# Kernel optimization log

Measured on AMD Instinct MI355X. Metric: run time of the kernel, lower is better.

Reference implementation:

```python
"""Two layers of a hybrid streaming encoder trunk (Hymba-style parallel head groups:
forgetting-attention heads + RG-LRU channel groups, then a squared-ReLU MLP), run for
two request groups that share every parameter array.

Inputs
  x_prompt   (BATCH, SEQ, D_MODEL)          first SEQ frames of BATCH new streams (positions 0..SEQ-1)
  x_sample   (DEC_BATCH, DEC_SEQ, D_MODEL)  next DEC_SEQ frames of DEC_BATCH running streams
  cache_k    (DEPTH, DEC_BATCH, PAST_LEN, N_HEADS, HEAD_DIM)  QK-normed keys of the past frames
  cache_v    (DEPTH, DEC_BATCH, PAST_LEN, N_HEADS, HEAD_DIM)  values of the past frames
  cache_logf (DEPTH, DEC_BATCH, PAST_LEN, N_HEADS)            per-row, per-head log forget value
  state_h    (DEPTH, DEC_BATCH, LRU_WIDTH)                    RG-LRU hidden state
  state_conv (DEPTH, DEC_BATCH, CONV_W - 1, LRU_WIDTH)        last conv input rows
  + weights (leading DEPTH axis).

Output tuple
  (y_prompt   (BATCH, SEQ, D_MODEL),
   y_sample   (DEC_BATCH, DEC_SEQ, D_MODEL),
   k_prompt   (DEPTH, BATCH, SEQ, N_HEADS, HEAD_DIM),
   v_prompt   (DEPTH, BATCH, SEQ, N_HEADS, HEAD_DIM),
   logf_prompt(DEPTH, BATCH, SEQ, N_HEADS),
   h_prompt   (DEPTH, BATCH, LRU_WIDTH),
   conv_prompt(DEPTH, BATCH, CONV_W - 1, LRU_WIDTH),
   k_sample   (DEPTH, DEC_BATCH, DEC_SEQ, N_HEADS, HEAD_DIM),
   v_sample   (DEPTH, DEC_BATCH, DEC_SEQ, N_HEADS, HEAD_DIM),
   logf_sample(DEPTH, DEC_BATCH, DEC_SEQ, N_HEADS),
   h_sample   (DEPTH, DEC_BATCH, LRU_WIDTH),
   conv_sample(DEPTH, DEC_BATCH, CONV_W - 1, LRU_WIDTH))
"""
import math
import jax, jax.numpy as jnp
from jax import lax

D_MODEL = 1024
BATCH = 32
SEQ = 2048
DEPTH = 2
DEC_BATCH = 32
DEC_SEQ = 16
PAST_LEN = 1024

N_HEADS = 8
HEAD_DIM = 64
ATTN_WIDTH = N_HEADS * HEAD_DIM
LRU_WIDTH = D_MODEL - ATTN_WIDTH
LRU_BLOCKS = 8
LRU_BLOCK_DIM = LRU_WIDTH // LRU_BLOCKS
CONV_W = 4
RGLRU_C = 8.0
D_FF = 4 * D_MODEL
Q_BLOCK = 128
EPS = 1e-6
ATTN_SCALE = 1.0 / math.sqrt(HEAD_DIM)
SPLITS = (ATTN_WIDTH, 2 * ATTN_WIDTH, 3 * ATTN_WIDTH, 3 * ATTN_WIDTH + N_HEADS,
          3 * ATTN_WIDTH + N_HEADS + LRU_WIDTH)
IN_WIDTH = 3 * ATTN_WIDTH + N_HEADS + 2 * LRU_WIDTH


def rms_norm(x, g):
    xf = x.astype(jnp.float32)
    y = xf * lax.rsqrt(jnp.mean(xf * xf, axis=-1, keepdims=True) + EPS)
    return (y * g).astype(x.dtype)


def fox_attend(q, k, v, cq, ck, q_pos, k_pos):
    """q (B,Tq,H,Dh), k/v (B,Tk,H,Dh), cq (B,Tq,H), ck (B,Tk,H) cumulative log-forget.
    logit[t,s] = q_t.k_s/sqrt(d) + c_t - c_s  (= sum_{s<j<=t} log f_j), for s <= t."""
    s = jnp.einsum('bqhd,bkhd->bhqk', q, k, preferred_element_type=jnp.float32) * ATTN_SCALE
    s = s + jnp.transpose(cq, (0, 2, 1))[:, :, :, None] - jnp.transpose(ck, (0, 2, 1))[:, :, None, :]
    mask = k_pos[None, :] <= q_pos[:, None]
    s = jnp.where(mask[None, None], s, -jnp.inf)
    p = jax.nn.softmax(s, axis=-1).astype(v.dtype)
    return jnp.einsum('bhqk,bkhd->bqhd', p, v)


def fox_prompt(q, k, v, logf):
    B, T, H, Dh = q.shape
    c = jnp.cumsum(logf, axis=1)
    nb = T // Q_BLOCK
    qb = jnp.transpose(q.reshape(B, nb, Q_BLOCK, H, Dh), (1, 0, 2, 3, 4))
    cqb = jnp.transpose(c.reshape(B, nb, Q_BLOCK, H), (1, 0, 2, 3))
    posb = jnp.arange(T, dtype=jnp.int32).reshape(nb, Q_BLOCK)
    kpos = jnp.arange(T, dtype=jnp.int32)

    def one_block(args):
        qi, cqi, pi = args
        return fox_attend(qi, k, v, cqi, c, pi, kpos)

    out = lax.map(one_block, (qb, cqb, posb))
    return jnp.transpose(out, (1, 0, 2, 3, 4)).reshape(B, T, H, Dh)


def fox_sample(q, k, v, logf, k_past, v_past, logf_past):
    P = k_past.shape[1]
    T = q.shape[1]
    k_all = jnp.concatenate([k_past.astype(k.dtype), k], axis=1)
    v_all = jnp.concatenate([v_past.astype(v.dtype), v], axis=1)
    c_all = jnp.cumsum(jnp.concatenate([logf_past.astype(jnp.float32), logf], axis=1), axis=1)
    q_pos = P + jnp.arange(T, dtype=jnp.int32)
    k_pos = jnp.arange(P + T, dtype=jnp.int32)
    return fox_attend(q, k_all, v_all, c_all[:, P:], c_all, q_pos, k_pos)


def causal_conv(x, buf, w, b):
    """x (B,T,W), buf (B,CONV_W-1,W) previous input rows, w (CONV_W,W), b (W,)."""
    T = x.shape[1]
    xp = jnp.concatenate([buf.astype(x.dtype), x], axis=1)
    y = sum(xp[:, j:j + T] * w[j] for j in range(CONV_W)) + b
    return y.astype(x.dtype), xp[:, -(CONV_W - 1):]


def rg_lru(x, h0, w_ga, b_ga, w_gx, b_gx, lam):
    """Real-gated linear recurrent unit. x (B,T,W), h0 (B,W)."""
    B, T, W = x.shape
    xb = x.reshape(B, T, LRU_BLOCKS, LRU_BLOCK_DIM)
    r = jax.nn.sigmoid((jnp.einsum('btnc,ncd->btnd', xb, w_ga).reshape(B, T, W) + b_ga).astype(jnp.float32))
    i = jax.nn.sigmoid((jnp.einsum('btnc,ncd->btnd', xb, w_gx).reshape(B, T, W) + b_gx).astype(jnp.float32))
    log_a = -RGLRU_C * r * jax.nn.softplus(-lam.astype(jnp.float32))
    a = jnp.exp(log_a)
    bterm = jnp.sqrt(-jnp.expm1(2.0 * log_a)) * (i * x.astype(jnp.float32))
    bterm = bterm.at[:, 0].add(a[:, 0] * h0.astype(jnp.float32))

    def combine(left, right):
        a1, b1 = left
        a2, b2 = right
        return a1 * a2, a2 * b1 + b2

    _, h = lax.associative_scan(combine, (a, bterm), axis=1)
    return h, h[:, -1]


def hybrid_layer(x, past, ln1, w_in, b_f, q_gain, k_gain, conv_w, conv_b, w_ga, b_ga,
                 w_gx, b_gx, lam, g_ao, g_lo, w_out, ln2, w_up, w_down):
    B, T, _ = x.shape
    h = rms_norm(x, ln1)
    proj = h @ w_in
    q, k, v, f, xr, yg = jnp.split(proj, SPLITS, axis=-1)
    q = rms_norm(q.reshape(B, T, N_HEADS, HEAD_DIM), q_gain)
    k = rms_norm(k.reshape(B, T, N_HEADS, HEAD_DIM), k_gain)
    v = v.reshape(B, T, N_HEADS, HEAD_DIM)
    logf = jax.nn.log_sigmoid((f + b_f).astype(jnp.float32))

    if past is None:
        attn = fox_prompt(q, k, v, logf)
        h0 = jnp.zeros((B, LRU_WIDTH), jnp.float32)
        conv_buf = jnp.zeros((B, CONV_W - 1, LRU_WIDTH), x.dtype)
    else:
        k_past, v_past, logf_past, h0, conv_buf = past
        attn = fox_sample(q, k, v, logf, k_past, v_past, logf_past)

    xc, new_conv = causal_conv(xr, conv_buf, conv_w, conv_b)
    hs, h_last = rg_lru(xc, h0, w_ga, b_ga, w_gx, b_gx, lam)
    lru_out = jax.nn.gelu(yg) * hs.astype(x.dtype)

    mixed = jnp.concatenate([rms_norm(attn.reshape(B, T, ATTN_WIDTH), g_ao),
                             rms_norm(lru_out, g_lo)], axis=-1)
    x = x + mixed @ w_out
    h2 = rms_norm(x, ln2)
    x = x + jnp.square(jax.nn.relu(h2 @ w_up)) @ w_down
    return x, (k, v, logf, h_last, new_conv)


def setup_inputs(seed: int = 0) -> dict:
    key = jax.random.key(seed)
    ks = jax.random.split(key, 32)
    f32 = jnp.float32
    nrm = lambda k, shape, s: jax.random.normal(k, shape, f32) * s
    u = jax.random.uniform(ks[14], (DEPTH, LRU_WIDTH), f32, 0.9, 0.999)
    return {
        "x_prompt": nrm(ks[0], (BATCH, SEQ, D_MODEL), 1.0),
        "x_sample": nrm(ks[1], (DEC_BATCH, DEC_SEQ, D_MODEL), 1.0),
        "cache_k": nrm(ks[2], (DEPTH, DEC_BATCH, PAST_LEN, N_HEADS, HEAD_DIM), 1.0),
        "cache_v": nrm(ks[3], (DEPTH, DEC_BATCH, PAST_LEN, N_HEADS, HEAD_DIM), 1.0),
        "cache_logf": jax.nn.log_sigmoid(3.0 + nrm(ks[4], (DEPTH, DEC_BATCH, PAST_LEN, N_HEADS), 1.0)),
        "state_h": nrm(ks[5], (DEPTH, DEC_BATCH, LRU_WIDTH), 0.5),
        "state_conv": nrm(ks[6], (DEPTH, DEC_BATCH, CONV_W - 1, LRU_WIDTH), 1.0),
        "ln1": 1.0 + nrm(ks[7], (DEPTH, D_MODEL), 0.02),
        "w_in": nrm(ks[8], (DEPTH, D_MODEL, IN_WIDTH), D_MODEL ** -0.5),
        "b_f": 3.0 + nrm(ks[9], (DEPTH, N_HEADS), 0.5),
        "q_gain": 1.0 + nrm(ks[10], (DEPTH, HEAD_DIM), 0.02),
        "k_gain": 1.0 + nrm(ks[11], (DEPTH, HEAD_DIM), 0.02),
        "conv_w": nrm(ks[12], (DEPTH, CONV_W, LRU_WIDTH), CONV_W ** -0.5),
        "conv_b": nrm(ks[13], (DEPTH, LRU_WIDTH), 0.02),
        "w_gate_a": nrm(ks[15], (DEPTH, LRU_BLOCKS, LRU_BLOCK_DIM, LRU_BLOCK_DIM), LRU_BLOCK_DIM ** -0.5),
        "b_gate_a": nrm(ks[16], (DEPTH, LRU_WIDTH), 0.1),
        "w_gate_x": nrm(ks[17], (DEPTH, LRU_BLOCKS, LRU_BLOCK_DIM, LRU_BLOCK_DIM), LRU_BLOCK_DIM ** -0.5),
        "b_gate_x": nrm(ks[18], (DEPTH, LRU_WIDTH), 0.1),
        "lru_lambda": jnp.log(u) - jnp.log1p(-u),
        "g_attn_out": 1.0 + nrm(ks[19], (DEPTH, ATTN_WIDTH), 0.02),
        "g_lru_out": 1.0 + nrm(ks[20], (DEPTH, LRU_WIDTH), 0.02),
        "w_out": nrm(ks[21], (DEPTH, D_MODEL, D_MODEL), D_MODEL ** -0.5),
        "ln2": 1.0 + nrm(ks[22], (DEPTH, D_MODEL), 0.02),
        "w_up": nrm(ks[23], (DEPTH, D_MODEL, D_FF), D_MODEL ** -0.5),
        "w_down": nrm(ks[24], (DEPTH, D_FF, D_MODEL), D_FF ** -0.5),
    }


def reference(x_prompt, x_sample, cache_k, cache_v, cache_logf, state_h, state_conv,
              ln1, w_in, b_f, q_gain, k_gain, conv_w, conv_b, w_gate_a, b_gate_a,
              w_gate_x, b_gate_x, lru_lambda, g_attn_out, g_lru_out, w_out, ln2, w_up, w_down):
    yp, ys = x_prompt, x_sample
    kp, vp, fp, hp, cp = [], [], [], [], []
    kss, vss, fss, hss, css = [], [], [], [], []
    for l in range(DEPTH):
        params = (ln1[l], w_in[l], b_f[l], q_gain[l], k_gain[l], conv_w[l], conv_b[l],
                  w_gate_a[l], b_gate_a[l], w_gate_x[l], b_gate_x[l], lru_lambda[l],
                  g_attn_out[l], g_lru_out[l], w_out[l], ln2[l], w_up[l], w_down[l])
        yp, (k1, v1, f1, h1, c1) = hybrid_layer(yp, None, *params)
        ys, (k2, v2, f2, h2, c2) = hybrid_layer(
            ys, (cache_k[l], cache_v[l], cache_logf[l], state_h[l], state_conv[l]), *params)
        kp.append(k1); vp.append(v1); fp.append(f1); hp.append(h1); cp.append(c1)
        kss.append(k2); vss.append(v2); fss.append(f2); hss.append(h2); css.append(c2)
    return (yp, ys,
            jnp.stack(kp), jnp.stack(vp), jnp.stack(fp), jnp.stack(hp), jnp.stack(cp),
            jnp.stack(kss), jnp.stack(vss), jnp.stack(fss), jnp.stack(hss), jnp.stack(css))
```

## Files before the change

kernel.hip:

```cpp
#include <hip/hip_runtime.h>
#include <hip/hip_cooperative_groups.h>
#include <hip/hip_bf16.h>
#include <cstdio>
#include <cstdint>
#include <cmath>
namespace cg = cooperative_groups;

constexpr int DM_ = 1024, NB_ = 32, T_ = 2048, DB_ = 32, DT_ = 16, PAST_ = 1024, NH_ = 8, HD_ = 64, AW_ = 512, LW_ = 512, FF_ = 4096, DEPTH_ = 2;
constexpr int MP_ = NB_ * T_;
constexpr int MS_ = DB_ * DT_;
constexpr int M_ = MP_ + MS_;
constexpr int NIN_ = 2816;
constexpr int INW_ = 2568;
constexpr float EPS_ = 1e-6f;
constexpr float LOG2E_ = 1.4426950408889634f;
constexpr float C2_ = 0.125f * 1.4426950408889634f;

namespace pg8 {
#define PG8_LAS __attribute__((address_space(3)))
typedef unsigned short bf16_t;
typedef short bf16x8 __attribute__((ext_vector_type(8)));
typedef float f32x4 __attribute__((ext_vector_type(4)));
typedef unsigned u32x4 __attribute__((ext_vector_type(4)));
constexpr int BM = 256, BK = 64, HALF = 128, HTB = HALF * BK * 2  , STAGE_BYTES = 8 * HTB, NXCD = 8, WGM = 8;
// ... 24 lines not shown
__device__ __forceinline__ float gelu_tanh(float x) {
    const float u = 0.7978845608028654f * (x + 0.044715f * x * x * x);
    const float e = __builtin_amdgcn_exp2f(-2.0f * 1.4426950408889634f * u);
    return x * __builtin_amdgcn_rcpf(1.0f + e);
}
__device__ __forceinline__ float log_sigmoid_f(float z) { return fminf(z, 0.f) - log1pf(__expf(-fabsf(z))); }

struct EpiIn {
    static constexpr bool PERM = true, AFTER_DRAIN = false;
    bf16_t* act; float* out; size_t slot; int l; const float *ss, *qg, *kg, *bfp;
    __device__ __forceinline__ void operator()(const f32x4 (&acc)[2][2][4][2], const Unit& u, int wr, int wc, int fr, int fq) const {
        const int kind = u.pn >> 1;
        const bool samp = u.pm >= (65536 / 256);
        const int colb = (u.pn & 1) * 256 + 64 * wc + 8 * fq;
        f32x4 g[2][2];
#pragma unroll
        for (int bj = 0; bj < 2; ++bj)
#pragma unroll
            for (int n = 0; n < 2; ++n) {
                g[bj][n] = (f32x4){1.f, 1.f, 1.f, 1.f};
                if (kind == 0) g[bj][n] = *(const f32x4*)(qg + 32 * bj + 8 * fq + 4 * n) * (0.125f * 1.4426950408889634f);
                if (kind == 1) g[bj][n] = *(const f32x4*)(kg + 32 * bj + 8 * fq + 4 * n);
            }
#pragma unroll
        for (int ai = 0; ai < 2; ++ai)
#pragma unroll
            for (int m = 0; m < 4; ++m) {
                const int row = u.pm * BM + ai * HALF + wr * 64 + m * 16 + fr;
                const float rs = 1.0f / sqrtf(ss[row] * (1.0f / 1024.0f) + 1e-6f);
                f32x4 v[2][2];
#pragma unroll
                for (int bj = 0; bj < 2; ++bj)
#pragma unroll
                    for (int n = 0; n < 2; ++n) v[bj][n] = acc[ai][bj][m][n] * rs;
                if (kind <= 1) {
                    float s = 0.f;
#pragma unroll
                    for (int bj = 0; bj < 2; ++bj)
#pragma unroll
                        for (int n = 0; n < 2; ++n) { const f32x4 x = v[bj][n]; s += (x[0] * x[0] + x[1] * x[1]) + (x[2] * x[2] + x[3] * x[3]); }
                    s += __shfl_xor(s, 16); s += __shfl_xor(s, 32);
                    const float inv = 1.0f / sqrtf(s * (1.0f / 64.0f) + 1e-6f);
#pragma unroll
                    for (int bj = 0; bj < 2; ++bj)
#pragma unroll
                        for (int n = 0; n < 2; ++n) v[bj][n] = v[bj][n] * inv * g[bj][n];
                }
                if (kind == 5) {
                    if (wc == 0 && fq == 0) {
                        float* lf = out + (samp ? (size_t)204079104 + (size_t)l * 4096 + (size_t)(row - 65536) * 8 : (size_t)201850880 + (size_t)l * 524288 + (size_t)row * 8);
#pragma unroll
                        for (int n = 0; n < 2; ++n) { const f32x4 b = *(const f32x4*)(bfp + 4 * n); f32x4 o;
#pragma unroll
                            for (int j = 0; j < 4; ++j) o[j] = log_sigmoid_f(v[0][n][j] + b[j]);
                            *(f32x4*)(lf + 4 * n) = o; }
                    }
                } else {
                    if (kind == 4) {
#pragma unroll
                        for (int bj = 0; bj < 2; ++bj)
#pragma unroll
                            for (int n = 0; n < 2; ++n)
#pragma unroll
                                for (int j = 0; j < 4; ++j) v[bj][n][j] = gelu_tanh(v[bj][n][j]);
                    }
// ... 1 lines not shown
#pragma unroll
                    for (int bj = 0; bj < 2; ++bj) { u32x4 w; w.x = cvt_pk_bf16(v[bj][0][0], v[bj][0][1]); w.y = cvt_pk_bf16(v[bj][0][2], v[bj][0][3]); w.z = cvt_pk_bf16(v[bj][1][0], v[bj][1][1]); w.w = cvt_pk_bf16(v[bj][1][2], v[bj][1][3]);
                        *(u32x4*)(rowp + 32 * bj) = w; }
                    if (kind == 1 || kind == 2) {
                        const size_t ob = samp ? (size_t)203030528 + (size_t)(kind - 1) * 524288 + (size_t)l * 262144 + (size_t)(row - 65536) * 512
                                               : (size_t)67633152 + (size_t)(kind - 1) * 67108864 + (size_t)l * 33554432 + (size_t)row * 512;
                        float* op = out + ob + colb;
#pragma unroll
                        for (int bj = 0; bj < 2; ++bj)
#pragma unroll
                            for (int n = 0; n < 2; ++n) *(f32x4*)(op + 32 * bj + 4 * n) = v[bj][n];
                    }
                }
            }
    }
};

struct EpiRes {
    static constexpr bool PERM = true, AFTER_DRAIN = false;
    const float* xin_p; const float* xin_s; float* yout; bf16_t* xb; float* ssacc; int wb;
    __device__ __forceinline__ void operator()(const f32x4 (&acc)[2][2][4][2], const Unit& u, int wr, int wc, int fr, int fq) const {
        const bool samp = u.pm >= (65536 / 256);
        const int col0 = u.pn * BM + wc * 32 + 8 * fq;
#pragma unroll
        for (int ai = 0; ai < 2; ++ai)
#pragma unroll
            for (int m = 0; m < 4; ++m) {
                const int row = u.pm * BM + ai * HALF + wr * 64 + m * 16 + fr;
                const float* xr_ = samp ? xin_s + (size_t)(row - 65536) * 1024 : xin_p + (size_t)row * 1024;
                float* yr = yout + (size_t)row * 1024;
                float s = 0.f;
#pragma unroll
                for (int bj = 0; bj < 2; ++bj) {
                    f32x4 x0 = *(const f32x4*)(xr_ + col0 + bj * HALF) + acc[ai][bj][m][0];
                    f32x4 x1 = *(const f32x4*)(xr_ + col0 + bj * HALF + 4) + acc[ai][bj][m][1];
                    *(f32x4*)(yr + col0 + bj * HALF) = x0; *(f32x4*)(yr + col0 + bj * HALF + 4) = x1;
                    if (wb) {
                        s += (x0[0] * x0[0] + x0[1] * x0[1]) + (x0[2] * x0[2] + x0[3] * x0[3]) + (x1[0] * x1[0] + x1[1] * x1[1]) + (x1[2] * x1[2] + x1[3] * x1[3]);
                        u32x4 w; w.x = cvt_pk_bf16(x0[0], x0[1]); w.y = cvt_pk_bf16(x0[2], x0[3]); w.z = cvt_pk_bf16(x1[0], x1[1]); w.w = cvt_pk_bf16(x1[2], x1[3]);
                        *(u32x4*)(xb + (size_t)row * 1024 + col0 + bj * HALF) = w;
                    }
                }
                if (wb) { s += __shfl_xor(s, 16); s += __shfl_xor(s, 32); if (fq == 0) atomicAdd(ssacc + row, s); }
            }
    }
};

struct EpiUp {
    static constexpr bool PERM = true, AFTER_DRAIN = false;
    bf16_t* H; const float* ss;
    __device__ __forceinline__ void operator()(const f32x4 (&acc)[2][2][4][2], const Unit& u, int wr, int wc, int fr, int fq) const {
        const int col0 = u.pn * BM + wc * 32 + 8 * fq;
#pragma unroll
        for (int ai = 0; ai < 2; ++ai)
#pragma unroll
            for (int m = 0; m < 4; ++m) {
                const int row = u.pm * BM + ai * HALF + wr * 64 + m * 16 + fr;
                const float rs = 1.0f / sqrtf(ss[row] * (1.0f / 1024.0f) + 1e-6f);
                bf16_t* hr = H + (size_t)row * 4096 + col0;
#pragma unroll
                for (int bj = 0; bj < 2; ++bj) {
                    f32x4 x0 = acc[ai][bj][m][0] * rs, x1 = acc[ai][bj][m][1] * rs;
#pragma unroll
                    for (int j = 0; j < 4; ++j) { const float a = fmaxf(x0[j], 0.f), b = fmaxf(x1[j], 0.f); x0[j] = a * a; x1[j] = b * b; }
                    u32x4 w; w.x = cvt_pk_bf16(x0[0], x0[1]); w.y = cvt_pk_bf16(x0[2], x0[3]); w.z = cvt_pk_bf16(x1[0], x1[1]); w.w = cvt_pk_bf16(x1[2], x1[3]);
                    *(u32x4*)(hr + bj * HALF) = w;
                }
            }
    }
};

template <class Epi, class Sched, bool ALIGN_EPI = false, bool SP2 = false, bool HEADPERM = false>
__device__ __forceinline__ void gemm_phase(PG8_LAS unsigned char* lds, const Gemm g, const Sched& S, const Epi& E) {
    int tid_l = threadIdx.x; asm volatile("" : "+v"(tid_l)); const int tid = tid_l, wid = __builtin_amdgcn_readfirstlane(tid >> 6), lane = tid & 63, wr = wid >> 2, wc = wid & 3, fr = lane & 15, fq = lane >> 4;
    const int K = g.K, nt = K / BK;
    unsigned voffA[2], voffB[2];
#pragma unroll
    for (int i = 0; i < 2; ++i) { int R, C; stage_rc(tid * 16 + i * 8192, R, C); const int Rb0 = Epi::PERM ? ((R & ~31) + perm32(R & 31)) : R; const int Rb = HEADPERM ? (64 * (Rb0 >> 5) + (Rb0 & 31)) : Rb0;
        voffA[i] = (unsigned)(R * K + C) * 2u; voffB[i] = (unsigned)(Rb * K + C) * 2u; }
    const size_t kstep = (size_t)(BK * 2);
    const size_t hstep = (size_t)HALF * K * 2;
// ... 377 lines not shown
__device__ __forceinline__ void transpose_item(const float* W, int K, int Nsrc, const float* gain, const float* gain2, bf16* WT, LAS float* scr, int kb, int nb, int lane) {
    const int k0 = 64 * kb, n0 = 32 * nb;
    int sc = n0 + (lane & 31);
    if (MODE == 1) { const int r = sc; sc = r < 1536 ? r : (r < 2560 ? r + 8 : (r < 2568 ? r - 1024 : -1)); }
#pragma unroll 8
    for (int i = 0; i < 32; ++i) { const int kk = 2 * i + (lane >> 5); const int k = k0 + kk;
        float gsc = 1.f; if (gain) gsc = (gain2 && k >= 512) ? gain2[k - 512] : gain[k];
        scr[kk * 33 + (lane & 31)] = sc >= 0 ? W[(size_t)k * Nsrc + sc] * gsc : 0.f; }
    asm volatile("s_waitcnt lgkmcnt(0)" ::: "memory");
    const int c = lane & 7;
#pragma unroll
    for (int j = 0; j < 4; ++j) { const int n = (lane >> 3) + 8 * j; const LAS float* s = scr + (8 * c) * 33 + n;
        v4u o; o.x = pk2(s[0 * 33], s[1 * 33]); o.y = pk2(s[2 * 33], s[3 * 33]); o.z = pk2(s[4 * 33], s[5 * 33]); o.w = pk2(s[6 * 33], s[7 * 33]);
        *(v4u*)(WT + (size_t)(n0 + n) * K + k0 + 8 * c) = o; }
    asm volatile("s_waitcnt lgkmcnt(0)" ::: "memory");
}

struct LayerP {
    const float *conv_w, *conv_b, *wga, *bga, *wgx, *bgx, *lam, *state_h, *state_conv;
    const bf16 *XR, *YG; bf16* LRUO;
    float *h_p, *conv_p, *h_s, *conv_s;
};

__device__ __forceinline__ void lru_unit(LAS unsigned char* lds, const int tid, const LayerP& P, const int b, const int n, const bool samp) {
    LAS bf16* WT = (LAS bf16*)(lds);
    LAS float* xrS = (LAS float*)(lds + 18432);
    LAS float* xcS = (LAS float*)(lds + 35584);
    LAS bf16* xcB = (LAS bf16*)(lds + 51968);
    LAS float* aS = (LAS float*)(lds + 61184);
    LAS float* bS = (LAS float*)(lds + 77568);
    LAS float* sgA = (LAS float*)(lds + 93952);
    LAS float* sgB = (LAS float*)(lds + 96000);
    LAS float* hS = (LAS float*)(lds + 98048);
    const int lane = tid & 63, w = tid >> 6;
    const int Tn = samp ? DT_ : T_; const int R0 = samp ? MP_ + b * DT_ : b * T_; const int ch0 = n * 64;
    for (int e = tid; e < 8192; e += 512) { const int c = e >> 7, j = e & 127;
        const float v = (j < 64) ? P.wga[(size_t)(ch0 + c) * 64 + j] : P.wgx[(size_t)(ch0 + c) * 64 + (j - 64)];
        WT[j * 72 + c] = (bf16)f2bf(v); }
    if (tid < 64) hS[tid] = samp ? P.state_h[b * 512 + ch0 + tid] : 0.f;
    const float cw0 = P.conv_w[0 * 512 + ch0 + lane], cw1 = P.conv_w[1 * 512 + ch0 + lane], cw2 = P.conv_w[2 * 512 + ch0 + lane], cw3 = P.conv_w[3 * 512 + ch0 + lane], cbb = P.conv_b[ch0 + lane];
    const int jt = w & 3, th = w >> 2, cm = 16 * jt + (lane & 15);
    const float ba = P.bga[ch0 + cm], bx = P.bgx[ch0 + cm];
    const float sp8 = 8.0f * LOG2E_ * log1pf(__expf(-P.lam[ch0 + cm]));
    __syncthreads();
    bf16x8 Ba[2], Bx[2];
#pragma unroll
    for (int ks = 0; ks < 2; ++ks) {
        Ba[ks] = *(const LAS bf16x8*)(WT + (16 * jt + (lane & 15)) * 72 + 32 * ks + 8 * (lane >> 4));
        Bx[ks] = *(const LAS bf16x8*)(WT + (64 + 16 * jt + (lane & 15)) * 72 + 32 * ks + 8 * (lane >> 4));
    }
    for (int t0 = 0; t0 < Tn; t0 += 64) {
        const int nvalid = (Tn - t0) < 64 ? (Tn - t0) : 64;
        for (int e = tid; e < 67 * 64; e += 512) { const int i = e >> 6, c = e & 63; const int tau = t0 + i - 3; float v = 0.f;
            if (tau >= 0) { if (tau < Tn) v = bf2f(P.XR[(size_t)(R0 + tau) * 512 + ch0 + c]); }
            else if (samp) v = P.state_conv[(size_t)(b * 3 + (tau + 3)) * 512 + ch0 + c];
            xrS[e] = v; }
        __syncthreads();
#pragma unroll
        for (int i = 0; i < 8; ++i) { const int t = w + 8 * i;
            const float v = cbb + cw0 * xrS[t * 64 + lane] + cw1 * xrS[(t + 1) * 64 + lane] + cw2 * xrS[(t + 2) * 64 + lane] + cw3 * xrS[(t + 3) * 64 + lane];
            xcS[t * 64 + lane] = v; xcB[t * 72 + lane] = (bf16)f2bf(v); }
        __syncthreads();
#pragma unroll
        for (int q = 0; q < 2; ++q) { const int tt = 2 * th + q; f32x4 da = {0.f, 0.f, 0.f, 0.f}, dx = {0.f, 0.f, 0.f, 0.f};
#pragma unroll
            for (int ks = 0; ks < 2; ++ks) { const bf16x8 A = *(const LAS bf16x8*)(xcB + (16 * tt + (lane & 15)) * 72 + 32 * ks + 8 * (lane >> 4));
                da = __builtin_amdgcn_mfma_f32_16x16x32_bf16(A, Ba[ks], da, 0, 0, 0); dx = __builtin_amdgcn_mfma_f32_16x16x32_bf16(A, Bx[ks], dx, 0, 0, 0); }
#pragma unroll
            for (int r = 0; r < 4; ++r) { const int t = 16 * tt + 4 * (lane >> 4) + r;
                const float rg = sigm(da[r] + ba), ig = sigm(dx[r] + bx); const float xc = xcS[t * 64 + cm];
                const float a = __builtin_amdgcn_exp2f(-sp8 * rg); const float bb = sqrtf(fmaxf(1.0f - a * a, 0.f)) * ig * xc;
                aS[t * 64 + cm] = a; bS[t * 64 + cm] = bb; } }
        __syncthreads();
        float av[8], bv[8]; float Ac = 1.f, Bc = 0.f;
#pragma unroll
        for (int k = 0; k < 8; ++k) { av[k] = aS[(8 * w + k) * 64 + lane]; bv[k] = bS[(8 * w + k) * 64 + lane]; Bc = av[k] * Bc + bv[k]; Ac *= av[k]; }
        sgA[w * 64 + lane] = Ac; sgB[w * 64 + lane] = Bc;
        __syncthreads();
        float h = hS[lane];
        for (int s = 0; s < w; ++s) h = sgA[s * 64 + lane] * h + sgB[s * 64 + lane];
        float hfin = 0.f; const bool owner = ((nvalid - 1) >> 3) == w;
#pragma unroll
        for (int k = 0; k < 8; ++k) { const int t = 8 * w + k; h = av[k] * h + bv[k];
            if (t < nvalid) { const size_t o = (size_t)(R0 + t0 + t) * 512 + ch0 + lane; const float g = bf2f(P.YG[o]); P.LRUO[o] = (bf16)f2bf(g * h); }
            if (k == ((nvalid - 1) & 7)) hfin = h; }
        __syncthreads();
        if (owner) hS[lane] = hfin;
        if (t0 + 64 >= Tn) {
            float* ho = samp ? P.h_s : P.h_p; float* co = samp ? P.conv_s : P.conv_p;
            if (owner) ho[b * 512 + ch0 + lane] = hfin;
            if (tid < 192) co[(size_t)(b * 3 + w) * 512 + ch0 + lane] = xrS[(nvalid + w) * 64 + lane];
        }
    }
    __syncthreads();
}

__device__ __forceinline__ void cumsum_unit(LAS unsigned char* lds, const int tid, const float* lf  , float* cbo) {
    LAS float* wt = (LAS float*)lds;
    const int lane = tid & 63, w = tid >> 6;
    float v[4];
#pragma unroll
    for (int i = 0; i < 4; ++i) v[i] = lf[(size_t)(4 * tid + i) * 8];
    const float s = (v[0] + v[1]) + (v[2] + v[3]); float inc = s;
#pragma unroll
    for (int o = 1; o < 64; o <<= 1) { const float y = __shfl_up(inc, o); if (lane >= o) inc += y; }
    if (lane == 63) wt[w] = inc;
    __syncthreads();
    float off = 0.f; for (int i = 0; i < w; ++i) off += wt[i];
    float c = off + inc - s; f32x4 o;
#pragma unroll
    for (int i = 0; i < 4; ++i) { c += v[i]; o[i] = -c * LOG2E_; }
    *(f32x4*)(cbo + 4 * tid) = o;
    __syncthreads();
}

struct SampP { const bf16* Q; bf16* O; const float *ck, *cv, *clf, *ks, *vs, *lfs; };
__device__ __forceinline__ void sattn_unit(LAS unsigned char* lds, const int tid, const SampP& P, const int b, const int h) {
// ... 96 lines not shown
    (void)win_t; (void)wout_t; (void)wup_t; (void)wdn_t; (void)kp; (void)vp; (void)lfp; (void)ksm; (void)vsm; (void)lfs;
__global__ void __launch_bounds__(512, 2) hymba_fwd(Args args_unused) {
    extern __shared__ __attribute__((aligned(16))) unsigned char lds_raw[];
    cg::grid_group grid = cg::this_grid();
    LAS unsigned char* lds = (LAS unsigned char*)lds_raw;
    const ArgsK ap = (ArgsK)__builtin_amdgcn_kernarg_segment_ptr();
    const int G = gridDim.x, bid = blockIdx.x;
    const int lo = ap->ph_lo, hi = ap->ph_hi;
#define IN(k) (lo <= (k) && (k) < hi)
#define SEAM(k) do { if (IN(k) && IN((k) + 1)) grid.sync(); } while (0)

    if (PK(0) && IN(0)) {
        PH_BEGIN();
        LAS float* scr = (LAS float*)(lds + wave * 16384);
        constexpr int I_IN = 16 * 88, I_OUT = 16 * 32, I_UP = 16 * 128, I_DN = 64 * 32, I_L = I_IN + I_OUT + I_UP + I_DN;
        for (int it = gw; it < 2 * I_L; it += NGW) {
            const int l = it / I_L; int r = it % I_L;
            bf16* wl = (bf16*)(ws + WS_W + (size_t)l * WS_WL);
            if (r < I_IN) { transpose_item<1>(A->in[8] + (size_t)l * 1024 * INW_, 1024, INW_, A->in[7] + l * 1024, nullptr, wl, scr, r / 88, r % 88, lane); continue; } r -= I_IN;
            if (r < I_OUT) { transpose_item<0>(A->in[21] + (size_t)l * 1024 * 1024, 1024, 1024, A->in[19] + l * 512, A->in[20] + l * 512, (bf16*)((unsigned char*)wl + 6 * MiB), scr, r / 32, r % 32, lane); continue; } r -= I_OUT;
            if (r < I_UP) { transpose_item<0>(A->in[23] + (size_t)l * 1024 * 4096, 1024, 4096, A->in[22] + l * 1024, nullptr, (bf16*)((unsigned char*)wl + 8 * MiB), scr, r / 128, r % 128, lane); continue; } r -= I_UP;
            transpose_item<0>(A->in[24] + (size_t)l * 4096 * 1024, 4096, 1024, nullptr, nullptr, (bf16*)((unsigned char*)wl + 16 * MiB), scr, r / 32, r % 32, lane);
        }
        for (int m = gw; m < M_; m += NGW) {
            const float* xr = m < MP_ ? A->in[0] + (size_t)m * 1024 : A->in[1] + (size_t)(m - MP_) * 1024;
            f32x4 v[4]; float s = 0.f;
#pragma unroll
            for (int j = 0; j < 4; ++j) { v[j] = *(const f32x4*)(xr + 256 * j + 4 * lane); s += (v[j][0] * v[j][0] + v[j][1] * v[j][1]) + (v[j][2] * v[j][2] + v[j][3] * v[j][3]); }
            s = wave_sum(s);
#pragma unroll
            for (int j = 0; j < 4; ++j) { v2u o; o.x = pk2(v[j][0], v[j][1]); o.y = pk2(v[j][2], v[j][3]); *(v2u*)(XB + (size_t)m * 1024 + 256 * j + 4 * lane) = o; }
            if (lane == 0) { ssb[m] = s; ssb[M_ + m] = 0.f; ssb[2 * M_ + m] = 0.f; ssb[3 * M_ + m] = 0.f; }
        }
    }
    SEAM(0);

#pragma unroll 1
    for (int l = 0; l < DEPTH_; ++l) {
        const int pb = 1 + 7 * l;
        if (PK(1) && IN(pb)) {
            PH_BEGIN(); LAYER_PTRS();
            pg8::Gemm g{XB, win_t, M_, NIN_, 1024}; pg8::StaticOrder S; S.init(M_, NIN_, G, bid);
            pg8::EpiIn E{QO, out, SLOT / 2, l, ssb + (size_t)l * M_, A->in[10] + l * 64, A->in[11] + l * 64, A->in[9] + l * 8};
            pg8::gemm_phase<pg8::EpiIn, pg8::StaticOrder, true, true, true>(lds, g, S, E);
        }
        SEAM(pb);

        if (PK(2) && IN(pb + 1)) {
            PH_BEGIN(); LAYER_PTRS();
            LayerP P;
            P.conv_w = A->in[12] + l * 2048; P.conv_b = A->in[13] + l * 512; P.wga = A->in[14] + (size_t)l * 32768; P.bga = A->in[15] + l * 512;
            P.wgx = A->in[16] + (size_t)l * 32768; P.bgx = A->in[17] + l * 512; P.lam = A->in[18] + l * 512;
            P.state_h = A->in[5] + (size_t)l * DB_ * 512; P.state_conv = A->in[6] + (size_t)l * DB_ * 3 * 512;
            P.XR = XRB; P.YG = YGB; P.LRUO = LRUO;
            P.h_p = out + O_HP + (size_t)l * NB_ * 512; P.conv_p = out + O_CP + (size_t)l * NB_ * 3 * 512; P.h_s = out + O_HS + (size_t)l * DB_ * 512; P.conv_s = out + O_CS + (size_t)l * DB_ * 3 * 512;
            for (int u = bid; u < 256; u += G) lru_unit(lds, tid, P, u >> 3, u & 7, false);
            for (int u = bid; u < 256; u += G) lru_unit(lds, tid, P, u >> 3, u & 7, true);
            for (int u = bid; u < 256; u += G) cumsum_unit(lds, tid, lfp + (size_t)(u >> 3) * T_ * 8 + (u & 7), cbp + (size_t)u * T_);
        }
        SEAM(pb + 1);

        if (PK(3) && IN(pb + 2)) {
            PH_BEGIN(); LAYER_PTRS();
            if (PK(8)) for (int u = bid; u < 256; u += G) {
#pragma unroll 1
                for (int qb = 7; qb >= 0; --qb)
                    attn_body::attn_unit<8>(u >> 3, u & 7, qb, (const attn_body::bf16*)QO, (const attn_body::bf16*)KB, (const attn_body::bf16*)VB, (attn_body::bf16*)QO, cbp + (size_t)u * T_, (char*)lds_raw);
            }
            SampP SPp{QO, QO, A->in[2] + (size_t)l * DB_ * PAST_ * 512, A->in[3] + (size_t)l * DB_ * PAST_ * 512, A->in[4] + (size_t)l * DB_ * PAST_ * 8, ksm, vsm, lfs};
            if (PK(9)) for (int u = bid; u < 256; u += G) sattn_unit(lds, tid, SPp, u >> 3, u & 7);
        }
        SEAM(pb + 2);

        if (PK(4) && IN(pb + 3)) {
            PH_BEGIN(); LAYER_PTRS();
            for (int m = gw; m < M_; m += NGW) {
                const v4u a = *(const v4u*)(QO + (size_t)m * 512 + 8 * lane), c = *(const v4u*)(LRUO + (size_t)m * 512 + 8 * lane);
                float fa[8], fc[8]; float sa = 0.f, sc = 0.f;
#pragma unroll
                for (int j = 0; j < 4; ++j) { fa[2 * j] = bf2f(a[j] & 0xffffu); fa[2 * j + 1] = bf2f(a[j] >> 16); fc[2 * j] = bf2f(c[j] & 0xffffu); fc[2 * j + 1] = bf2f(c[j] >> 16); }
#pragma unroll
                for (int j = 0; j < 8; ++j) { sa += fa[j] * fa[j]; sc += fc[j] * fc[j]; }
                sa = wave_sum(sa); sc = wave_sum(sc);
                const float ra = 1.0f / sqrtf(sa * (1.0f / 512.0f) + EPS_), rc = 1.0f / sqrtf(sc * (1.0f / 512.0f) + EPS_);
                v4u oa, oc;
#pragma unroll
                for (int j = 0; j < 4; ++j) { oa[j] = pk2(fa[2 * j] * ra, fa[2 * j + 1] * ra); oc[j] = pk2(fc[2 * j] * rc, fc[2 * j + 1] * rc); }
                *(v4u*)(MIX + (size_t)m * 1024 + 8 * lane) = oa; *(v4u*)(MIX + (size_t)m * 1024 + 512 + 8 * lane) = oc;
            }
        }
        SEAM(pb + 3);

        if (PK(5) && IN(pb + 4)) {
            PH_BEGIN(); LAYER_PTRS();
            pg8::Gemm g{MIX, wout_t, M_, 1024, 1024}; pg8::StaticOrder S; S.init(M_, 1024, G, bid);
            pg8::EpiRes E{l == 0 ? A->in[0] : out, l == 0 ? A->in[1] : out + (size_t)MP_ * 1024, out, XB, ssb + (size_t)(2 + l) * M_, 1};
            pg8::gemm_phase<pg8::EpiRes, pg8::StaticOrder, true, true, false>(lds, g, S, E);
        }
        SEAM(pb + 4);

        if (PK(6) && IN(pb + 5)) {
            PH_BEGIN(); LAYER_PTRS();
            pg8::Gemm g{XB, wup_t, M_, FF_, 1024}; pg8::StaticOrder S; S.init(M_, FF_, G, bid);
            pg8::EpiUp E{HB, ssb + (size_t)(2 + l) * M_};
            pg8::gemm_phase<pg8::EpiUp, pg8::StaticOrder, true, true, false>(lds, g, S, E);
        }
        SEAM(pb + 5);

        if (PK(7) && IN(pb + 6)) {
            PH_BEGIN(); LAYER_PTRS();
            pg8::Gemm g{HB, wdn_t, M_, 1024, FF_}; pg8::StaticOrder S; S.init(M_, 1024, G, bid);
            pg8::EpiRes E{out, out + (size_t)MP_ * 1024, out, XB, ssb + (size_t)M_, l == 0 ? 1 : 0};
            pg8::gemm_phase<pg8::EpiRes, pg8::StaticOrder, true, true, false>(lds, g, S, E);
        }
        SEAM(pb + 6);
    }
#undef IN
#undef SEAM
}

extern "C" void kernel_launch(void* const* d_in, const int* in_sizes, int n_in, void* d_out, int out_size, void* d_ws, size_t ws_size, hipStream_t stream) {
    static int grid = 0;
    if (grid == 0) {
        if (n_in != 25 || (size_t)out_size != O_END || ws_size < WS_END) { fprintf(stderr, "kernel_launch: unexpected problem (n_in %d out %d ws %zu need %zu)\n", n_in, out_size, ws_size, (size_t)WS_END); grid = -1; return; }
        int dev = 0, cus = 0, per_cu = 0;
        hipGetDevice(&dev); hipDeviceGetAttribute(&cus, hipDeviceAttributeMultiprocessorCount, dev);
        if (hipFuncSetAttribute((const void*)hymba_fwd, hipFuncAttributeMaxDynamicSharedMemorySize, LDS_BYTES) != hipSuccess) { fprintf(stderr, "kernel_launch: hipFuncSetAttribute failed\n"); (void)hipGetLastError(); }
        if (hipOccupancyMaxActiveBlocksPerMultiprocessor(&per_cu, (const void*)hymba_fwd, 512, LDS_BYTES) != hipSuccess || per_cu < 1) { fprintf(stderr, "kernel_launch: occupancy query says %d\n", per_cu); per_cu = 1; (void)hipGetLastError(); }
// ... 12 lines not shown
```

Before: 5.387 ms.

## Batch epilogue loads, vectorize LRU I/O via LDS, widen attention template, use fast rsq

The GEMM epilogues now prefetch row scales and residual inputs ahead of use and compute norms with the hardware rsq instruction. The RG-LRU unit loads conv inputs and gates as 16-byte vectors, prefetches the next chunk, and stages gated outputs in LDS for coalesced stores. The input-norm and mix-norm loops each process four rows per wave to raise memory parallelism, and the attention template parameter changes from 8 to 64. The approximate rsq/sqrt builtins may change numerics slightly, and the extra prefetched values raise register pressure.

After: 4.863 ms. -9.7%, faster.

```diff
diff --git a/kernel.hip b/kernel.hip
--- a/kernel.hip
+++ b/kernel.hip
@@ -70,12 +70,17 @@
                 if (kind == 0) g[bj][n] = *(const f32x4*)(qg + 32 * bj + 8 * fq + 4 * n) * (0.125f * 1.4426950408889634f);
                 if (kind == 1) g[bj][n] = *(const f32x4*)(kg + 32 * bj + 8 * fq + 4 * n);
             }
+        float rsv[2][4];
+#pragma unroll
+        for (int ai = 0; ai < 2; ++ai)
+#pragma unroll
+            for (int m = 0; m < 4; ++m) rsv[ai][m] = ss[u.pm * BM + ai * HALF + wr * 64 + m * 16 + fr];
 #pragma unroll
         for (int ai = 0; ai < 2; ++ai)
 #pragma unroll
             for (int m = 0; m < 4; ++m) {
                 const int row = u.pm * BM + ai * HALF + wr * 64 + m * 16 + fr;
-                const float rs = 1.0f / sqrtf(ss[row] * (1.0f / 1024.0f) + 1e-6f);
+                const float rs = __builtin_amdgcn_rsqf(rsv[ai][m] * (1.0f / 1024.0f) + 1e-6f);
                 f32x4 v[2][2];
 #pragma unroll
                 for (int bj = 0; bj < 2; ++bj)
@@ -88,7 +93,7 @@
 #pragma unroll
                         for (int n = 0; n < 2; ++n) { const f32x4 x = v[bj][n]; s += (x[0] * x[0] + x[1] * x[1]) + (x[2] * x[2] + x[3] * x[3]); }
                     s += __shfl_xor(s, 16); s += __shfl_xor(s, 32);
-                    const float inv = 1.0f / sqrtf(s * (1.0f / 64.0f) + 1e-6f);
+                    const float inv = __builtin_amdgcn_rsqf(s * (1.0f / 64.0f) + 1e-6f);
 #pragma unroll
                     for (int bj = 0; bj < 2; ++bj)
 #pragma unroll
@@ -136,18 +141,23 @@
     __device__ __forceinline__ void operator()(const f32x4 (&acc)[2][2][4][2], const Unit& u, int wr, int wc, int fr, int fq) const {
         const bool samp = u.pm >= (65536 / 256);
         const int col0 = u.pn * BM + wc * 32 + 8 * fq;
-#pragma unroll
-        for (int ai = 0; ai < 2; ++ai)
+        const float* xbase = samp ? xin_s + (size_t)(u.pm * BM - 65536) * 1024 : xin_p + (size_t)(u.pm * BM) * 1024;
+#pragma unroll
+        for (int ai = 0; ai < 2; ++ai) {
+            f32x4 pre[4][2][2];
+#pragma unroll
+            for (int m = 0; m < 4; ++m) { const float* xr_ = xbase + (size_t)(ai * HALF + wr * 64 + m * 16 + fr) * 1024 + col0;
+#pragma unroll
+                for (int bj = 0; bj < 2; ++bj) { pre[m][bj][0] = *(const f32x4*)(xr_ + bj * HALF); pre[m][bj][1] = *(const f32x4*)(xr_ + bj * HALF + 4); } }
 #pragma unroll
             for (int m = 0; m < 4; ++m) {
                 const int row = u.pm * BM + ai * HALF + wr * 64 + m * 16 + fr;
-                const float* xr_ = samp ? xin_s + (size_t)(row - 65536) * 1024 : xin_p + (size_t)row * 1024;
                 float* yr = yout + (size_t)row * 1024;
                 float s = 0.f;
 #pragma unroll
                 for (int bj = 0; bj < 2; ++bj) {
-                    f32x4 x0 = *(const f32x4*)(xr_ + col0 + bj * HALF) + acc[ai][bj][m][0];
-                    f32x4 x1 = *(const f32x4*)(xr_ + col0 + bj * HALF + 4) + acc[ai][bj][m][1];
+                    const f32x4 x0 = pre[m][bj][0] + acc[ai][bj][m][0];
+                    const f32x4 x1 = pre[m][bj][1] + acc[ai][bj][m][1];
                     *(f32x4*)(yr + col0 + bj * HALF) = x0; *(f32x4*)(yr + col0 + bj * HALF + 4) = x1;
                     if (wb) {
                         s += (x0[0] * x0[0] + x0[1] * x0[1]) + (x0[2] * x0[2] + x0[3] * x0[3]) + (x1[0] * x1[0] + x1[1] * x1[1]) + (x1[2] * x1[2] + x1[3] * x1[3]);
@@ -157,6 +167,8 @@
                 }
                 if (wb) { s += __shfl_xor(s, 16); s += __shfl_xor(s, 32); if (fq == 0) atomicAdd(ssacc + row, s); }
             }
+            asm volatile("" ::: "memory");
+        }
     }
 };
 
@@ -165,12 +177,17 @@
     bf16_t* H; const float* ss;
     __device__ __forceinline__ void operator()(const f32x4 (&acc)[2][2][4][2], const Unit& u, int wr, int wc, int fr, int fq) const {
         const int col0 = u.pn * BM + wc * 32 + 8 * fq;
+        float rsv[2][4];
+#pragma unroll
+        for (int ai = 0; ai < 2; ++ai)
+#pragma unroll
+            for (int m = 0; m < 4; ++m) rsv[ai][m] = ss[u.pm * BM + ai * HALF + wr * 64 + m * 16 + fr];
 #pragma unroll
         for (int ai = 0; ai < 2; ++ai)
 #pragma unroll
             for (int m = 0; m < 4; ++m) {
                 const int row = u.pm * BM + ai * HALF + wr * 64 + m * 16 + fr;
-                const float rs = 1.0f / sqrtf(ss[row] * (1.0f / 1024.0f) + 1e-6f);
+                const float rs = __builtin_amdgcn_rsqf(rsv[ai][m] * (1.0f / 1024.0f) + 1e-6f);
                 bf16_t* hr = H + (size_t)row * 4096 + col0;
 #pragma unroll
                 for (int bj = 0; bj < 2; ++bj) {
@@ -594,6 +611,7 @@
     float *h_p, *conv_p, *h_s, *conv_s;
 };
 
+__device__ __forceinline__ unsigned cvt1bf(float v) { unsigned r; asm volatile("v_cvt_pk_bf16_f32 %0, %1, %1" : "=v"(r) : "v"(v)); return r; }
 __device__ __forceinline__ void lru_unit(LAS unsigned char* lds, const int tid, const LayerP& P, const int b, const int n, const bool samp) {
     LAS bf16* WT = (LAS bf16*)(lds);
     LAS float* xrS = (LAS float*)(lds + 18432);
@@ -604,11 +622,13 @@
     LAS float* sgA = (LAS float*)(lds + 93952);
     LAS float* sgB = (LAS float*)(lds + 96000);
     LAS float* hS = (LAS float*)(lds + 98048);
+    LAS bf16* ygS = (LAS bf16*)(lds + 98304);
+    LAS bf16* outS = (LAS bf16*)(lds + 106496);
     const int lane = tid & 63, w = tid >> 6;
     const int Tn = samp ? DT_ : T_; const int R0 = samp ? MP_ + b * DT_ : b * T_; const int ch0 = n * 64;
     for (int e = tid; e < 8192; e += 512) { const int c = e >> 7, j = e & 127;
         const float v = (j < 64) ? P.wga[(size_t)(ch0 + c) * 64 + j] : P.wgx[(size_t)(ch0 + c) * 64 + (j - 64)];
-        WT[j * 72 + c] = (bf16)f2bf(v); }
+        WT[j * 72 + c] = (bf16)cvt1bf(v); }
     if (tid < 64) hS[tid] = samp ? P.state_h[b * 512 + ch0 + tid] : 0.f;
     const float cw0 = P.conv_w[0 * 512 + ch0 + lane], cw1 = P.conv_w[1 * 512 + ch0 + lane], cw2 = P.conv_w[2 * 512 + ch0 + lane], cw3 = P.conv_w[3 * 512 + ch0 + lane], cbb = P.conv_b[ch0 + lane];
     const int jt = w & 3, th = w >> 2, cm = 16 * jt + (lane & 15);
@@ -621,17 +641,30 @@
         Ba[ks] = *(const LAS bf16x8*)(WT + (16 * jt + (lane & 15)) * 72 + 32 * ks + 8 * (lane >> 4));
         Bx[ks] = *(const LAS bf16x8*)(WT + (64 + 16 * jt + (lane & 15)) * 72 + 32 * ks + 8 * (lane >> 4));
     }
+    const int vr = tid >> 3, c8 = (tid & 7) * 8;
+    const bf16* xrp = P.XR + (size_t)R0 * 512 + ch0 + c8; const bf16* ygp = P.YG + (size_t)R0 * 512 + ch0 + c8; bf16* lop = P.LRUO + (size_t)R0 * 512 + ch0 + c8;
+    v4u xq, xq2, yq;
+#define LRU_LOADX(T0) do { const int tau = (T0) + vr - 3; const v4u z_ = {0u, 0u, 0u, 0u}; \
+        xq = (tau >= 0 && tau < Tn) ? *(const v4u*)(xrp + (size_t)tau * 512) : z_; \
+        xq2 = (tid < 24 && tau + 64 < Tn) ? *(const v4u*)(xrp + (size_t)(tau + 64) * 512) : z_; \
+        yq = ((T0) + vr < Tn) ? *(const v4u*)(ygp + (size_t)((T0) + vr) * 512) : z_; } while (0)
+    LRU_LOADX(0);
     for (int t0 = 0; t0 < Tn; t0 += 64) {
         const int nvalid = (Tn - t0) < 64 ? (Tn - t0) : 64;
-        for (int e = tid; e < 67 * 64; e += 512) { const int i = e >> 6, c = e & 63; const int tau = t0 + i - 3; float v = 0.f;
-            if (tau >= 0) { if (tau < Tn) v = bf2f(P.XR[(size_t)(R0 + tau) * 512 + ch0 + c]); }
-            else if (samp) v = P.state_conv[(size_t)(b * 3 + (tau + 3)) * 512 + ch0 + c];
-            xrS[e] = v; }
+        { f32x4 lo_, hi_; lo_[0] = bf2f(xq[0] & 0xffffu); lo_[1] = bf2f(xq[0] >> 16); lo_[2] = bf2f(xq[1] & 0xffffu); lo_[3] = bf2f(xq[1] >> 16);
+          hi_[0] = bf2f(xq[2] & 0xffffu); hi_[1] = bf2f(xq[2] >> 16); hi_[2] = bf2f(xq[3] & 0xffffu); hi_[3] = bf2f(xq[3] >> 16);
+          *(LAS f32x4*)(xrS + vr * 64 + c8) = lo_; *(LAS f32x4*)(xrS + vr * 64 + c8 + 4) = hi_;
+          if (tid < 24) { lo_[0] = bf2f(xq2[0] & 0xffffu); lo_[1] = bf2f(xq2[0] >> 16); lo_[2] = bf2f(xq2[1] & 0xffffu); lo_[3] = bf2f(xq2[1] >> 16);
+              hi_[0] = bf2f(xq2[2] & 0xffffu); hi_[1] = bf2f(xq2[2] >> 16); hi_[2] = bf2f(xq2[3] & 0xffffu); hi_[3] = bf2f(xq2[3] >> 16);
+              *(LAS f32x4*)(xrS + (64 + vr) * 64 + c8) = lo_; *(LAS f32x4*)(xrS + (64 + vr) * 64 + c8 + 4) = hi_; }
+          *(LAS v4u*)(ygS + vr * 64 + c8) = yq; }
+        if (samp && t0 == 0) { __syncthreads(); if (tid < 192) xrS[tid] = P.state_conv[(size_t)(b * 3 + w) * 512 + ch0 + lane]; }
         __syncthreads();
+        if (t0 + 64 < Tn) LRU_LOADX(t0 + 64);
 #pragma unroll
         for (int i = 0; i < 8; ++i) { const int t = w + 8 * i;
             const float v = cbb + cw0 * xrS[t * 64 + lane] + cw1 * xrS[(t + 1) * 64 + lane] + cw2 * xrS[(t + 2) * 64 + lane] + cw3 * xrS[(t + 3) * 64 + lane];
-            xcS[t * 64 + lane] = v; xcB[t * 72 + lane] = (bf16)f2bf(v); }
+            xcS[t * 64 + lane] = v; xcB[t * 72 + lane] = (bf16)cvt1bf(v); }
         __syncthreads();
 #pragma unroll
         for (int q = 0; q < 2; ++q) { const int tt = 2 * th + q; f32x4 da = {0.f, 0.f, 0.f, 0.f}, dx = {0.f, 0.f, 0.f, 0.f};
@@ -641,7 +674,7 @@
 #pragma unroll
             for (int r = 0; r < 4; ++r) { const int t = 16 * tt + 4 * (lane >> 4) + r;
                 const float rg = sigm(da[r] + ba), ig = sigm(dx[r] + bx); const float xc = xcS[t * 64 + cm];
-                const float a = __builtin_amdgcn_exp2f(-sp8 * rg); const float bb = sqrtf(fmaxf(1.0f - a * a, 0.f)) * ig * xc;
+                const float a = __builtin_amdgcn_exp2f(-sp8 * rg); const float bb = __builtin_amdgcn_sqrtf(fmaxf(1.0f - a * a, 0.f)) * ig * xc;
                 aS[t * 64 + cm] = a; bS[t * 64 + cm] = bb; } }
         __syncthreads();
         float av[8], bv[8]; float Ac = 1.f, Bc = 0.f;
@@ -654,10 +687,11 @@
         float hfin = 0.f; const bool owner = ((nvalid - 1) >> 3) == w;
 #pragma unroll
         for (int k = 0; k < 8; ++k) { const int t = 8 * w + k; h = av[k] * h + bv[k];
-            if (t < nvalid) { const size_t o = (size_t)(R0 + t0 + t) * 512 + ch0 + lane; const float g = bf2f(P.YG[o]); P.LRUO[o] = (bf16)f2bf(g * h); }
+            const float g = bf2f((unsigned)ygS[t * 64 + lane]); outS[t * 64 + lane] = (bf16)cvt1bf(g * h);
             if (k == ((nvalid - 1) & 7)) hfin = h; }
         __syncthreads();
         if (owner) hS[lane] = hfin;
+        if (vr < nvalid) *(v4u*)(lop + (size_t)(t0 + vr) * 512) = *(const LAS v4u*)(outS + vr * 64 + c8);
         if (t0 + 64 >= Tn) {
             float* ho = samp ? P.h_s : P.h_p; float* co = samp ? P.conv_s : P.conv_p;
             if (owner) ho[b * 512 + ch0 + lane] = hfin;
@@ -665,6 +699,7 @@
         }
     }
     __syncthreads();
+#undef LRU_LOADX
 }
 
 __device__ __forceinline__ void cumsum_unit(LAS unsigned char* lds, const int tid, const float* lf  , float* cbo) {
@@ -807,18 +842,26 @@
             if (r < I_UP) { transpose_item<0>(A->in[23] + (size_t)l * 1024 * 4096, 1024, 4096, A->in[22] + l * 1024, nullptr, (bf16*)((unsigned char*)wl + 8 * MiB), scr, r / 128, r % 128, lane); continue; } r -= I_UP;
             transpose_item<0>(A->in[24] + (size_t)l * 4096 * 1024, 4096, 1024, nullptr, nullptr, (bf16*)((unsigned char*)wl + 16 * MiB), scr, r / 32, r % 32, lane);
         }
-        for (int m = gw; m < M_; m += NGW) {
-            const float* xr = m < MP_ ? A->in[0] + (size_t)m * 1024 : A->in[1] + (size_t)(m - MP_) * 1024;
-            f32x4 v[4]; float s = 0.f;
-#pragma unroll
-            for (int j = 0; j < 4; ++j) { v[j] = *(const f32x4*)(xr + 256 * j + 4 * lane); s += (v[j][0] * v[j][0] + v[j][1] * v[j][1]) + (v[j][2] * v[j][2] + v[j][3] * v[j][3]); }
-            s = wave_sum(s);
-#pragma unroll
-            for (int j = 0; j < 4; ++j) { v2u o; o.x = pk2(v[j][0], v[j][1]); o.y = pk2(v[j][2], v[j][3]); *(v2u*)(XB + (size_t)m * 1024 + 256 * j + 4 * lane) = o; }
-            if (lane == 0) { ssb[m] = s; ssb[M_ + m] = 0.f; ssb[2 * M_ + m] = 0.f; ssb[3 * M_ + m] = 0.f; }
+        for (int m0 = gw * 4; m0 < M_; m0 += NGW * 4) {
+            f32x4 v[4][4];
+#pragma unroll
+            for (int r = 0; r < 4; ++r) { const int m = m0 + r; const float* xr = m < MP_ ? A->in[0] + (size_t)m * 1024 : A->in[1] + (size_t)(m - MP_) * 1024;
+#pragma unroll
+                for (int j = 0; j < 4; ++j) v[r][j] = *(const f32x4*)(xr + 256 * j + 4 * lane); }
+#pragma unroll
+            for (int r = 0; r < 4; ++r) { const int m = m0 + r; float s = 0.f;
+#pragma unroll
+                for (int j = 0; j < 4; ++j) s += (v[r][j][0] * v[r][j][0] + v[r][j][1] * v[r][j][1]) + (v[r][j][2] * v[r][j][2] + v[r][j][3] * v[r][j][3]);
+                s = wave_sum(s);
+#pragma unroll
+                for (int j = 0; j < 4; ++j) { v2u o; o.x = pk2(v[r][j][0], v[r][j][1]); o.y = pk2(v[r][j][2], v[r][j][3]); *(v2u*)(XB + (size_t)m * 1024 + 256 * j + 4 * lane) = o; }
+                if (lane == 0) { ssb[m] = s; ssb[M_ + m] = 0.f; ssb[2 * M_ + m] = 0.f; ssb[3 * M_ + m] = 0.f; } }
         }
     }
     SEAM(0);
+#ifdef PROBE_SYNC
+    for (int i_ = 0; i_ < 8; ++i_) grid.sync();
+#endif
 
 #pragma unroll 1
     for (int l = 0; l < DEPTH_; ++l) {
@@ -840,6 +883,9 @@
             P.XR = XRB; P.YG = YGB; P.LRUO = LRUO;
             P.h_p = out + O_HP + (size_t)l * NB_ * 512; P.conv_p = out + O_CP + (size_t)l * NB_ * 3 * 512; P.h_s = out + O_HS + (size_t)l * DB_ * 512; P.conv_s = out + O_CS + (size_t)l * DB_ * 3 * 512;
             for (int u = bid; u < 256; u += G) lru_unit(lds, tid, P, u >> 3, u & 7, false);
+#ifdef PROBE_LRU
+            for (int u = bid; u < 256; u += G) lru_unit(lds, tid, P, u >> 3, u & 7, false);
+#endif
             for (int u = bid; u < 256; u += G) lru_unit(lds, tid, P, u >> 3, u & 7, true);
             for (int u = bid; u < 256; u += G) cumsum_unit(lds, tid, lfp + (size_t)(u >> 3) * T_ * 8 + (u & 7), cbp + (size_t)u * T_);
         }
@@ -847,10 +893,17 @@
 
         if (PK(3) && IN(pb + 2)) {
             PH_BEGIN(); LAYER_PTRS();
+#ifdef PROBE_ATTN
+            for (int u = bid; u < 256; u += G) {
+#pragma unroll 1
+                for (int qb = 7; qb >= 0; --qb)
+                    attn_body::attn_unit<64>(u >> 3, u & 7, qb, (const attn_body::bf16*)QO, (const attn_body::bf16*)KB, (const attn_body::bf16*)VB, (attn_body::bf16*)MIX, cbp + (size_t)u * T_, (char*)lds_raw);
+            }
+#endif
             if (PK(8)) for (int u = bid; u < 256; u += G) {
 #pragma unroll 1
                 for (int qb = 7; qb >= 0; --qb)
-                    attn_body::attn_unit<8>(u >> 3, u & 7, qb, (const attn_body::bf16*)QO, (const attn_body::bf16*)KB, (const attn_body::bf16*)VB, (attn_body::bf16*)QO, cbp + (size_t)u * T_, (char*)lds_raw);
+                    attn_body::attn_unit<64>(u >> 3, u & 7, qb, (const attn_body::bf16*)QO, (const attn_body::bf16*)KB, (const attn_body::bf16*)VB, (attn_body::bf16*)QO, cbp + (size_t)u * T_, (char*)lds_raw);
             }
             SampP SPp{QO, QO, A->in[2] + (size_t)l * DB_ * PAST_ * 512, A->in[3] + (size_t)l * DB_ * PAST_ * 512, A->in[4] + (size_t)l * DB_ * PAST_ * 8, ksm, vsm, lfs};
             if (PK(9)) for (int u = bid; u < 256; u += G) sattn_unit(lds, tid, SPp, u >> 3, u & 7);
@@ -859,19 +912,23 @@
 
         if (PK(4) && IN(pb + 3)) {
             PH_BEGIN(); LAYER_PTRS();
-            for (int m = gw; m < M_; m += NGW) {
-                const v4u a = *(const v4u*)(QO + (size_t)m * 512 + 8 * lane), c = *(const v4u*)(LRUO + (size_t)m * 512 + 8 * lane);
-                float fa[8], fc[8]; float sa = 0.f, sc = 0.f;
-#pragma unroll
-                for (int j = 0; j < 4; ++j) { fa[2 * j] = bf2f(a[j] & 0xffffu); fa[2 * j + 1] = bf2f(a[j] >> 16); fc[2 * j] = bf2f(c[j] & 0xffffu); fc[2 * j + 1] = bf2f(c[j] >> 16); }
-#pragma unroll
-                for (int j = 0; j < 8; ++j) { sa += fa[j] * fa[j]; sc += fc[j] * fc[j]; }
-                sa = wave_sum(sa); sc = wave_sum(sc);
-                const float ra = 1.0f / sqrtf(sa * (1.0f / 512.0f) + EPS_), rc = 1.0f / sqrtf(sc * (1.0f / 512.0f) + EPS_);
-                v4u oa, oc;
-#pragma unroll
-                for (int j = 0; j < 4; ++j) { oa[j] = pk2(fa[2 * j] * ra, fa[2 * j + 1] * ra); oc[j] = pk2(fc[2 * j] * rc, fc[2 * j + 1] * rc); }
-                *(v4u*)(MIX + (size_t)m * 1024 + 8 * lane) = oa; *(v4u*)(MIX + (size_t)m * 1024 + 512 + 8 * lane) = oc;
+            for (int m0 = gw * 4; m0 < M_; m0 += NGW * 4) {
+                v4u a[4], c[4];
+#pragma unroll
+                for (int r = 0; r < 4; ++r) { a[r] = *(const v4u*)(QO + (size_t)(m0 + r) * 512 + 8 * lane); c[r] = *(const v4u*)(LRUO + (size_t)(m0 + r) * 512 + 8 * lane); }
+#pragma unroll
+                for (int r = 0; r < 4; ++r) { const int m = m0 + r;
+                    float fa[8], fc[8]; float sa = 0.f, sc = 0.f;
+#pragma unroll
+                    for (int j = 0; j < 4; ++j) { fa[2 * j] = bf2f(a[r][j] & 0xffffu); fa[2 * j + 1] = bf2f(a[r][j] >> 16); fc[2 * j] = bf2f(c[r][j] & 0xffffu); fc[2 * j + 1] = bf2f(c[r][j] >> 16); }
+#pragma unroll
+                    for (int j = 0; j < 8; ++j) { sa += fa[j] * fa[j]; sc += fc[j] * fc[j]; }
+                    sa = wave_sum(sa); sc = wave_sum(sc);
+                    const float ra = 1.0f / sqrtf(sa * (1.0f / 512.0f) + EPS_), rc = 1.0f / sqrtf(sc * (1.0f / 512.0f) + EPS_);
+                    v4u oa, oc;
+#pragma unroll
+                    for (int j = 0; j < 4; ++j) { oa[j] = pk2(fa[2 * j] * ra, fa[2 * j + 1] * ra); oc[j] = pk2(fc[2 * j] * rc, fc[2 * j + 1] * rc); }
+                    *(v4u*)(MIX + (size_t)m * 1024 + 8 * lane) = oa; *(v4u*)(MIX + (size_t)m * 1024 + 512 + 8 * lane) = oc; }
             }
         }
         SEAM(pb + 3);
@@ -889,6 +946,9 @@
             pg8::Gemm g{XB, wup_t, M_, FF_, 1024}; pg8::StaticOrder S; S.init(M_, FF_, G, bid);
             pg8::EpiUp E{HB, ssb + (size_t)(2 + l) * M_};
             pg8::gemm_phase<pg8::EpiUp, pg8::StaticOrder, true, true, false>(lds, g, S, E);
+#ifdef PROBE_UP2
+            pg8::gemm_phase<pg8::EpiUp, pg8::StaticOrder, true, true, false>(lds, g, S, E);
+#endif
         }
         SEAM(pb + 5);
 
```
